# Optimization experiments

Hardware: AMD Instinct MI355X
Metric: run time of the kernel (lower is better)

Reference implementation:

```python
"""Hybrid bidirectional encoder trunk: DEPTH layers of [sandwich-normed parallel token mixers (bidirectional chunkwise retention + windowed GQA with sink) merged by per-channel sigmoid gates] followed by [sandwich-normed squared-ReLU MLP]. 16 learned meta tokens are prepended before layer 0 and dropped at the end.

Inputs: x (BATCH, SEQ, D_MODEL) float32 plus stacked per-layer parameters.
Output: (BATCH, SEQ, D_MODEL).
"""
import jax, jax.numpy as jnp
from jax import lax
import numpy as np

D_MODEL = 1024
BATCH = 8
SEQ = 2048
DEPTH = 4

N_META = 16
BLOCK = 128
WINDOW = 128
RET_HEADS = 8
RET_QK_DIM = D_MODEL // 16
RET_V_DIM = D_MODEL // 8
ATT_Q_HEADS = 8
ATT_KV_HEADS = 2
ATT_GROUP = ATT_Q_HEADS // ATT_KV_HEADS
ATT_HEAD_DIM = D_MODEL // 16
ROPE_DIM = ATT_HEAD_DIM // 4
ROPE_THETA = 500000.0
XPOS_THETA = 10000.0
D_FF = 4 * D_MODEL
EPS = 1e-6
NEG_INF = -1e30

RET_QK = RET_HEADS * RET_QK_DIM
RET_V = RET_HEADS * RET_V_DIM
ATT_Q = ATT_Q_HEADS * ATT_HEAD_DIM
ATT_KV = ATT_KV_HEADS * ATT_HEAD_DIM
SPLITS = (RET_QK, RET_QK, RET_V, RET_V, ATT_Q, ATT_KV, ATT_KV, D_MODEL, D_MODEL)
D_IN = sum(SPLITS)


def rms_norm(x, g):
    xf = x.astype(jnp.float32)
    y = xf * lax.rsqrt(jnp.mean(xf * xf, axis=-1, keepdims=True) + EPS)
    return (y * g.astype(jnp.float32)).astype(x.dtype)


def rotate(x, pos, theta, rot_dim):
    half = rot_dim // 2
    freqs = jnp.power(jnp.float32(theta), -jnp.arange(0, rot_dim, 2, dtype=jnp.float32) / rot_dim)
    ang = pos.astype(jnp.float32)[:, None] * freqs[None, :]
    cos = jnp.cos(ang)[:, None, :]
    sin = jnp.sin(ang)[:, None, :]
    xf = x.astype(jnp.float32)
    x1, x2 = xf[..., :half], xf[..., half:rot_dim]
    out = jnp.concatenate([x1 * cos - x2 * sin, x2 * cos + x1 * sin, xf[..., rot_dim:]], axis=-1)
    return out.astype(x.dtype)


def retention_dir(q, k, v, log_gamma, include_diag):
    C = q.shape[-2]
    idx = jnp.arange(C, dtype=jnp.float32)
    rel = idx[:, None] - idx[None, :]
    lg = log_gamma[:, None, None]
    mask = (rel >= 0) if include_diag else (rel > 0)
    decay_in = jnp.where(mask[None], jnp.exp(lg * jnp.maximum(rel, 0.0)[None]), 0.0)
    s = jnp.einsum('bhncd,bhnkd->bhnck', q, k) * decay_in[:, None]
    o_in = jnp.einsum('bhnck,bhnke->bhnce', s, v)
    k_dec = k * jnp.exp(lg * (C - 1 - idx)[None, :])[:, None, :, :].transpose(0, 1, 3, 2)
    kv = jnp.einsum('bhncd,bhnce->bhnde', k_dec, v)
    chunk_decay = jnp.exp(log_gamma * C)[:, None, None]

    def step(state, kv_n):
        return state * chunk_decay + kv_n, state

    init = jnp.zeros(kv.shape[:2] + kv.shape[3:], jnp.float32)
    _, s_prev = lax.scan(step, init, jnp.moveaxis(kv, 2, 0))
    s_prev = jnp.moveaxis(s_prev, 0, 2)
    q_dec = q * jnp.exp(lg * (idx + 1.0)[None, :])[:, None, :, :].transpose(0, 1, 3, 2)
    o_x = jnp.einsum('bhncd,bhnde->bhnce', q_dec, s_prev)
    return o_in + o_x


def retention_branch(q, k, v, gate, log_decay, pad):
    B, L = q.shape[:2]
    Lp = L + pad
    nc = Lp // BLOCK
    pos = jnp.arange(L)
    q = rotate(q, pos, XPOS_THETA, RET_QK_DIM) * (RET_QK_DIM ** -0.5)
    k = rotate(k, pos, XPOS_THETA, RET_QK_DIM)

    def chunk(t):
        t = jnp.pad(t.astype(jnp.float32), ((0, 0), (pad, 0), (0, 0), (0, 0)))
        return t.reshape(B, nc, BLOCK, t.shape[2], t.shape[3]).transpose(0, 3, 1, 2, 4)

    qc, kc, vc = chunk(q), chunk(k), chunk(v)
    flip = lambda t: t[:, :, ::-1, ::-1]
    o = retention_dir(qc, kc, vc, log_decay[0], True) + flip(
        retention_dir(flip(qc), flip(kc), flip(vc), log_decay[1], False))
    o = o.transpose(0, 2, 3, 1, 4).reshape(B, Lp, RET_HEADS, RET_V_DIM)[:, pad:]
    mu = jnp.mean(o, axis=-1, keepdims=True)
    var = jnp.mean(jnp.square(o - mu), axis=-1, keepdims=True)
    o = (o - mu) * lax.rsqrt(var + EPS)
    o = o.reshape(B, L, RET_V).astype(gate.dtype)
    return o * jax.nn.silu(gate)


def attention_branch(q, k, v, sink, pad):
    B, L = q.shape[:2]
    Lp = L + pad
    nb = Lp // BLOCK
    pos = jnp.arange(L)
    q = rotate(q, pos, ROPE_THETA, ROPE_DIM)
    k = rotate(k, pos, ROPE_THETA, ROPE_DIM)
    meta_k, meta_v = k[:, :N_META], v[:, :N_META]
    qb = jnp.pad(q, ((0, 0), (pad, 0), (0, 0), (0, 0))).reshape(
        B, nb, BLOCK, ATT_KV_HEADS, ATT_GROUP, ATT_HEAD_DIM)
    ext = ((0, 0), (pad + BLOCK, BLOCK), (0, 0), (0, 0))
    kb = jnp.pad(k, ext).reshape(B, nb + 2, BLOCK, ATT_KV_HEADS, ATT_HEAD_DIM)
    vb = jnp.pad(v, ext).reshape(B, nb + 2, BLOCK, ATT_KV_HEADS, ATT_HEAD_DIM)

    def band(t):
        return jnp.concatenate([t[:, :-2], t[:, 1:-1], t[:, 2:]], axis=2)

    kband, vband = band(kb), band(vb)
    qpos = jnp.arange(nb)[:, None] * BLOCK + jnp.arange(BLOCK)[None, :]
    kpos = (jnp.arange(nb)[:, None] - 1) * BLOCK + jnp.arange(3 * BLOCK)[None, :]
    valid = ((kpos[:, None, :] >= pad + N_META) & (kpos[:, None, :] < Lp)
             & (jnp.abs(qpos[:, :, None] - kpos[:, None, :]) <= WINDOW))
    scale = ATT_HEAD_DIM ** -0.5
    s_band = jnp.einsum('bnqgrd,bnkgd->bngrqk', qb, kband).astype(jnp.float32) * scale
    s_band = jnp.where(valid[None, :, None, None], s_band, NEG_INF)
    s_meta = jnp.einsum('bnqgrd,bmgd->bngrqm', qb, meta_k).astype(jnp.float32) * scale
    s_sink = jnp.broadcast_to(sink.astype(jnp.float32).reshape(1, 1, ATT_KV_HEADS, ATT_GROUP, 1, 1),
                              s_meta.shape[:-1] + (1,))
    p = jax.nn.softmax(jnp.concatenate([s_sink, s_meta, s_band], axis=-1), axis=-1).astype(v.dtype)
    o = (jnp.einsum('bngrqm,bmgd->bnqgrd', p[..., 1:1 + N_META], meta_v)
         + jnp.einsum('bngrqk,bnkgd->bnqgrd', p[..., 1 + N_META:], vband))
    return o.reshape(B, Lp, ATT_Q)[:, pad:]


def setup_inputs(seed: int = 0) -> dict:
    key = jax.random.key(seed)
    ks = jax.random.split(key, 14)
    f = jnp.float32
    nrm = lambda k, shape, s: jax.random.normal(k, shape, f) * s
    heads = np.arange(RET_HEADS)
    base = np.log(-np.log(1.0 - 2.0 ** (-5.0 - heads))).astype(np.float32)
    return {
        "x": nrm(ks[0], (BATCH, SEQ, D_MODEL), 1.0),
        "meta_tokens": nrm(ks[1], (N_META, D_MODEL), 1.0),
        "w_in": nrm(ks[2], (DEPTH, D_MODEL, D_IN), D_MODEL ** -0.5),
        "w_ret_o": nrm(ks[3], (DEPTH, RET_V, D_MODEL), RET_V ** -0.5),
        "w_att_o": nrm(ks[4], (DEPTH, ATT_Q, D_MODEL), ATT_Q ** -0.5),
        "w_mix_o": nrm(ks[5], (DEPTH, D_MODEL, D_MODEL), D_MODEL ** -0.5),
        "w_ff1": nrm(ks[6], (DEPTH, D_MODEL, D_FF), D_MODEL ** -0.5),
        "w_ff2": nrm(ks[7], (DEPTH, D_FF, D_MODEL), D_FF ** -0.5),
        "norm_mix_pre": 1.0 + nrm(ks[8], (DEPTH, D_MODEL), 0.02),
        "norm_mix_post": 1.0 + nrm(ks[9], (DEPTH, D_MODEL), 0.02),
        "norm_ff_pre": 1.0 + nrm(ks[10], (DEPTH, D_MODEL), 0.02),
        "norm_ff_post": 1.0 + nrm(ks[11], (DEPTH, D_MODEL), 0.02),
        "ret_decay": jnp.asarray(base)[None, None, :] + nrm(ks[12], (DEPTH, 2, RET_HEADS), 0.05),
        "attn_sink": nrm(ks[13], (DEPTH, ATT_Q_HEADS), 0.5),
    }


def reference(x, meta_tokens, w_in, w_ret_o, w_att_o, w_mix_o, w_ff1, w_ff2,
              norm_mix_pre, norm_mix_post, norm_ff_pre, norm_ff_post, ret_decay, attn_sink):
    B = x.shape[0]
    h = jnp.concatenate([jnp.broadcast_to(meta_tokens[None].astype(x.dtype), (B, N_META, D_MODEL)), x], axis=1)
    L = h.shape[1]
    pad = (-L) % BLOCK
    for l in range(DEPTH):
        u = rms_norm(h, norm_mix_pre[l])
        proj = u @ w_in[l]
        parts, off = [], 0
        for size in SPLITS:
            parts.append(proj[..., off:off + size])
            off += size
        q_r, k_r, v_r, g_r, q_a, k_a, v_a, gate_r, gate_a = parts
        log_decay = -jnp.exp(ret_decay[l].astype(jnp.float32))
        y_r = retention_branch(q_r.reshape(B, L, RET_HEADS, RET_QK_DIM),
                               k_r.reshape(B, L, RET_HEADS, RET_QK_DIM),
                               v_r.reshape(B, L, RET_HEADS, RET_V_DIM),
                               g_r, log_decay, pad) @ w_ret_o[l]
        y_a = attention_branch(q_a.reshape(B, L, ATT_Q_HEADS, ATT_HEAD_DIM),
                               k_a.reshape(B, L, ATT_KV_HEADS, ATT_HEAD_DIM),
                               v_a.reshape(B, L, ATT_KV_HEADS, ATT_HEAD_DIM),
                               attn_sink[l], pad) @ w_att_o[l]
        mix = (jax.nn.sigmoid(gate_r) * y_r + jax.nn.sigmoid(gate_a) * y_a) @ w_mix_o[l]
        h = h + rms_norm(mix, norm_mix_post[l])
        u = rms_norm(h, norm_ff_pre[l])
        ff = jnp.square(jax.nn.relu(u @ w_ff1[l])) @ w_ff2[l]
        h = h + rms_norm(ff, norm_ff_post[l])
    return h[:, N_META:]
```

## Files before the change

### kernel.hip

```cpp
#include <hip/hip_runtime.h>
#include <hip/hip_cooperative_groups.h>
#include <cstdio>
namespace cg = cooperative_groups;
#ifndef REP_G1
#define REP_G1 1
#endif
#ifndef REP_MX
#define REP_MX 1
#endif
#ifndef REP_FF
#define REP_FF 1
#endif
#ifndef REP_G23
#define REP_G23 1
#endif

#define LAS __attribute__((address_space(3)))
#define DI __device__ __forceinline__
typedef unsigned short bf16_t;
typedef short bf16x8 __attribute__((ext_vector_type(8)));
typedef short bf16x4 __attribute__((ext_vector_type(4)));
typedef float f32x4 __attribute__((ext_vector_type(4)));
typedef float f32x2 __attribute__((ext_vector_type(2)));
typedef unsigned u32x4 __attribute__((ext_vector_type(4)));
// ... 74 lines not shown
    else { const int m = row - RX; b = m >> 4; p = m & 15; pp = 112 + p; }
}

DI void unpack8(u32x4 w, f32x4& lo, f32x4& hi) {
    lo[0] = __uint_as_float(w.x << 16); lo[1] = __uint_as_float(w.x & 0xffff0000u); lo[2] = __uint_as_float(w.y << 16); lo[3] = __uint_as_float(w.y & 0xffff0000u);
    hi[0] = __uint_as_float(w.z << 16); hi[1] = __uint_as_float(w.z & 0xffff0000u); hi[2] = __uint_as_float(w.w << 16); hi[3] = __uint_as_float(w.w & 0xffff0000u);
}
DI void st8(bf16_t* p, f32x4 a, f32x4 b) { u32x4 w; w.x = pk2(a[0], a[1]); w.y = pk2(a[2], a[3]); w.z = pk2(b[0], b[1]); w.w = pk2(b[2], b[3]); *(u32x4*)p = w; }
struct EpiIn {
    unsigned char* proj; const float* tabR; const float* tabA; const float* rd; const float* rs;
    template <int SEC> DI f32x4 load_cs(int row, int col) const {
        int b, p, pp; row_bp(row, b, p, pp);
        if (SEC == 0 || SEC == 1) { const int w = col & 63; return *(const f32x4*)(tabR + ((size_t)p * 32 + (w >> 1)) * 2); }
        if (SEC == 4 || SEC == 5) { const int w = col & 63; if (w < 16) return *(const f32x4*)(tabA + ((size_t)p * 8 + (w >> 1)) * 2); }
        return (f32x4){1.f, 0.f, 1.f, 0.f};
    }
    template <int SEC> DI f32x4 xform(f32x4 v, f32x4 cs) const {
        f32x4 o = v;
        if (SEC == 0 || SEC == 1 || SEC == 4 || SEC == 5) {
            o[0] = v[0] * cs[0] - v[1] * cs[1]; o[1] = v[1] * cs[0] + v[0] * cs[1];
            o[2] = v[2] * cs[2] - v[3] * cs[3]; o[3] = v[3] * cs[2] + v[2] * cs[3];
            if (SEC == 0 || SEC == 4) o *= 0.125f;
        } else if (SEC == 3) {
#pragma unroll
            for (int jj = 0; jj < 4; ++jj) o[jj] = v[jj] * sigm(v[jj]);
        } else if (SEC == 7 || SEC == 8) {
#pragma unroll
            for (int jj = 0; jj < 4; ++jj) o[jj] = sigm(v[jj]);
        }
        return o;
    }
    template <int SEC> DI bf16_t* dst(int row, int col) const {
        if (SEC == 0) return (bf16_t*)(proj + P_QR) + (size_t)row * 512 + col;
        if (SEC == 1) return (bf16_t*)(proj + P_KR) + (size_t)row * 512 + (col - 512);
        if (SEC == 3) return (bf16_t*)(proj + P_GR) + (size_t)row * 1024 + (col - 2048);
        if (SEC == 4) return (bf16_t*)(proj + P_QA) + (size_t)row * 512 + (col - 3072);
        if (SEC == 5) return (bf16_t*)(proj + P_KA) + (size_t)row * 128 + (col - 3584);
        if (SEC == 7) return (bf16_t*)(proj + P_GATER) + (size_t)row * 1024 + (col - 3840);
        if (SEC == 8) return (bf16_t*)(proj + P_GATEA) + (size_t)row * 1024 + (col - 4864);
        return nullptr;
    }
    template <int SEC> DI void scatter(int row, int col, f32x4 o, float lgf, float lgb) const {
        if (SEC != 1 && SEC != 2 && SEC != 6) return;
        int b, p, pp; row_bp(row, b, p, pp);
        if (SEC == 1) {
            const int c = col & 511, w = c & 63, h = c >> 6;
            const int j = pp & 127;
            const float df = __expf(lgf * (float)(127 - j)), db = __expf(lgb * (float)j);
            const size_t base = ((size_t)(b * 8 + h) * 64 + w) * LP + pp;
            bf16_t* kf = (bf16_t*)(proj + P_KDF) + base; bf16_t* kb = (bf16_t*)(proj + P_KDB) + base;
#pragma unroll
            for (int jj = 0; jj < 4; ++jj) { kf[(size_t)jj * LP] = bf1(o[jj] * df); kb[(size_t)jj * LP] = bf1(o[jj] * db); }
        } else if (SEC == 2) {
            const int c = col - 1024, h = c >> 7, e = c & 127;
            bf16_t* vt = (bf16_t*)(proj + P_VRT) + ((size_t)(b * 8 + h) * 128 + e) * LP + pp;
#pragma unroll
            for (int jj = 0; jj < 4; ++jj) vt[(size_t)jj * LP] = bf1(o[jj]);
        } else {
            const int c = col - 3712, g = c >> 6, d = c & 63;
            bf16_t* vt = (bf16_t*)(proj + P_VAT) + ((size_t)(b * 2 + g) * 64 + d) * LP + pp;
#pragma unroll
            for (int jj = 0; jj < 4; ++jj) vt[(size_t)jj * LP] = bf1(o[jj]);
        }
    }
    template <int SEC> DI void body(int row, int col, f32x4 v, f32x4 cs, float lgf, float lgb) const {
        const f32x4 o = xform<SEC>(v * rs[row], cs);
        if (SEC != 2 && SEC != 6) st4(dst<SEC>(row, col), o);
        scatter<SEC>(row, col, o, lgf, lgb);
    }
    template <int SEC> DI void body2(int row, int col, f32x4 v0, f32x4 v1, f32x4 cs0, f32x4 cs1, float lgf, float lgb, float rsv) const {
        const f32x4 o0 = xform<SEC>(v0 * rsv, cs0), o1 = xform<SEC>(v1 * rsv, cs1);
        if (SEC != 2 && SEC != 6) st8(dst<SEC>(row, col), o0, o1);
        scatter<SEC>(row, col, o0, lgf, lgb); scatter<SEC>(row, col + 4, o1, lgf, lgb);
    }
    static DI int section(int col) {
        return col < 512 ? 0 : col < 1024 ? 1 : col < 2048 ? 2 : col < 3072 ? 3 : col < 3584 ? 4 : col < 3712 ? 5 : col < 3840 ? 6 : col < 4864 ? 7 : 8;
    }
    template <int SEC> DI void one(int row, int col, f32x4 v) const {
        float lgf = 0.f, lgb = 0.f;
        if (SEC == 1) { const int h = (col & 511) >> 6; lgf = -__expf(rd[h]); lgb = -__expf(rd[8 + h]); }
        body<SEC>(row, col, v, load_cs<SEC>(row, col), lgf, lgb);
    }
    DI void operator()(int row, int col, f32x4 v) const {
        switch (section(col)) {
            case 0: one<0>(row, col, v); break; case 1: one<1>(row, col, v); break; case 2: one<2>(row, col, v); break;
            case 3: one<3>(row, col, v); break; case 4: one<4>(row, col, v); break; case 5: one<5>(row, col, v); break;
            case 6: one<6>(row, col, v); break; case 7: one<7>(row, col, v); break; default: one<8>(row, col, v); break;
        }
    }
};
struct EpiF32 { bf16_t* out; DI void operator()(int row, int col, f32x4 v) const { st4(out + (size_t)row * 1024 + col, v); } };
struct EpiRelu2 { bf16_t* out; const float* rs; DI void operator()(int row, int col, f32x4 v) const {
    f32x4 o; const float r = rs[row];
#pragma unroll
    for (int jj = 0; jj < 4; ++jj) { const float t = fmaxf(v[jj] * r, 0.f); o[jj] = t * t; }
    st4(out + (size_t)row * 4096 + col, o); } };

constexpr int HALF = 128, BK = 64, HTB = HALF * BK * 2;
DI int lds_byte(int r, int c) { const int st = (r >> 4) * 2 + (c >> 5), rr = r & 15, cc = c & 31, ob = rr * 64 + cc * 2; return st * 1024 + (ob ^ (((ob >> 9) & 1) << 5)); }
DI int perm32(int rho) { const int n = rho >> 4, i = rho & 15; return 8 * (i >> 2) + 4 * n + (i & 3); }
DI void stage_rc(int b, int& R, int& C) { const int st = b / 1024, sb = b % 1024, swz = sb ^ (((sb >> 9) & 1) << 5); R = (st >> 1) * 16 + swz / 64; C = (st & 1) * 32 + (swz % 64) / 2; }

struct Unit { const char* A; const char* B; int nt, pm, pn, kind; };
struct TileOrder {
    int nM, nN, nwg, G, c;
    DI void init(int N) { nM = RX / 256; nN = N / 256; nwg = nM * nN; G = gridDim.x; c = blockIdx.x; }
    DI bool tile(int i, int& pm, int& pn) const {
        const long L = (long)i * G + c; if (L >= nwg) return false;
        int wgid = (int)L; { const int q = nwg / 8, r = nwg % 8, xcd = wgid % 8, off = wgid / 8; wgid = (xcd < r ? xcd * (q + 1) : r * (q + 1) + (xcd - r) * q) + off; }
        const int nig = 8 * nN, gid = wgid / nig, fm = gid * 8, gsz = (nM - fm) < 8 ? (nM - fm) : 8;
        pm = fm + ((wgid % nig) % gsz); pn = (wgid % nig) / gsz; return true;
    }
};
struct SchedPlain {
    TileOrder T; const char* A; const char* B; size_t tstep; int nt;
    DI bool next(int i, Unit& u) const { if (!T.tile(i, u.pm, u.pn)) return false; u.A = A + (size_t)u.pm * tstep; u.B = B + (size_t)u.pn * tstep; u.nt = nt; u.kind = 1; return true; }
};
struct SchedGate {
    TileOrder T; const char* A; const char* B; size_t tstep;
    DI bool next(int i, Unit& u) const { if (!T.tile(i >> 1, u.pm, u.pn)) return false; const int kind = i & 1; u.kind = kind;
        u.A = A + (size_t)u.pm * tstep + (kind ? 2048 : 0); u.B = B + (size_t)u.pn * tstep + (kind ? 2048 : 0); u.nt = kind ? 8 : 16; return true; }
};

template <class F> DI void for_acc(f32x4 (&acc)[2][2][4][2], const Unit& u, int wr, int wc, int fr, int fq, const F& f) {
#pragma unroll
    for (int bj = 0; bj < 2; ++bj)
#pragma unroll
        for (int ai = 0; ai < 2; ++ai)
#pragma unroll
            for (int m = 0; m < 4; ++m)
#pragma unroll
                for (int n = 0; n < 2; ++n)
                    f(u.pm * 256 + ai * HALF + wr * 64 + m * 16 + fr, u.pn * 256 + bj * HALF + wc * 32 + fq * 8 + n * 4, acc[ai][bj][m][n]);
}
template <class E> struct MainEpi { E e; DI bool run(f32x4 (&acc)[2][2][4][2], const Unit& u, int wr, int wc, int fr, int fq) const {
    for_acc(acc, u, wr, wc, fr, fq, [&](int row, int col, f32x4& v) { e(row, col, v); }); return false; } };
struct MainEpiIn { EpiIn e;
    template <int S> DI void sec_loop(f32x4 (&acc)[2][2][4][2], const Unit& u, int bj, int wr, int wc, int fr, int fq) const {
        const int colb = u.pn * 256 + bj * HALF + wc * 32 + fq * 8;
        float lgf = 0.f, lgb = 0.f;
        if (S == 1) { const int h = ((u.pn * 256 + bj * HALF + wc * 32) & 511) >> 6; lgf = -__expf(e.rd[h]); lgb = -__expf(e.rd[8 + h]); }
#pragma unroll
        for (int ai = 0; ai < 2; ++ai) {
            const int rowb = u.pm * 256 + ai * HALF + wr * 64 + fr;
            f32x4 cs[4][2]; float rsv[4];
#pragma unroll
            for (int m = 0; m < 4; ++m) { rsv[m] = e.rs[rowb + m * 16];
#pragma unroll
                for (int n = 0; n < 2; ++n) cs[m][n] = e.load_cs<S>(rowb + m * 16, colb + n * 4); }
#pragma unroll
            for (int m = 0; m < 4; ++m) e.body2<S>(rowb + m * 16, colb, acc[ai][bj][m][0], acc[ai][bj][m][1], cs[m][0], cs[m][1], lgf, lgb, rsv[m]);
        }
    }
    DI bool run(f32x4 (&acc)[2][2][4][2], const Unit& u, int wr, int wc, int fr, int fq) const {
        {
            const int sec0 = EpiIn::section(u.pn * 256);
#define SECCASE(S, BJ) case S: sec_loop<S>(acc, u, BJ, wr, wc, fr, fq); break;
            switch (sec0) { SECCASE(0, 0) SECCASE(1, 0) SECCASE(2, 0) SECCASE(3, 0) SECCASE(4, 0) SECCASE(5, 0) SECCASE(6, 0) SECCASE(7, 0) default: sec_loop<8>(acc, u, 0, wr, wc, fr, fq); break; }
            const int sec1 = EpiIn::section(u.pn * 256 + HALF);
            switch (sec1) { SECCASE(0, 1) SECCASE(1, 1) SECCASE(2, 1) SECCASE(3, 1) SECCASE(4, 1) SECCASE(5, 1) SECCASE(6, 1) SECCASE(7, 1) default: sec_loop<8>(acc, u, 1, wr, wc, fr, fq); break; }
#undef SECCASE
        }
        return false; } };
struct MainEpiGate { const bf16_t* gr; const bf16_t* ga; bf16_t* z;
    DI bool run(f32x4 (&acc)[2][2][4][2], const Unit& u, int wr, int wc, int fr, int fq) const {
        const bool k0 = (u.kind == 0);
#pragma unroll
        for (int bj = 0; bj < 2; ++bj)
#pragma unroll
            for (int ai = 0; ai < 2; ++ai) {
                const size_t base = (size_t)(u.pm * 256 + ai * HALF + wr * 64 + fr) * 1024 + (u.pn * 256 + bj * HALF + wc * 32 + fq * 8);
                u32x4 ra[4], rb[4];
#pragma unroll
                for (int m = 0; m < 4; ++m) { rb[m] = *(const u32x4*)(ga + base + (size_t)m * 16 * 1024); if (k0) ra[m] = *(const u32x4*)(gr + base + (size_t)m * 16 * 1024); else ra[m] = rb[m]; }
#pragma unroll
                for (int m = 0; m < 4; ++m) {
                    f32x4 a0, a1, b0, b1; unpack8(ra[m], a0, a1); unpack8(rb[m], b0, b1);
                    f32x4& v0 = acc[ai][bj][m][0]; f32x4& v1 = acc[ai][bj][m][1];
                    if (k0) {
#pragma unroll
                        for (int jj = 0; jj < 4; ++jj) { v0[jj] *= a0[jj] * __builtin_amdgcn_rcpf(fmaxf(b0[jj], 1e-30f)); v1[jj] *= a1[jj] * __builtin_amdgcn_rcpf(fmaxf(b1[jj], 1e-30f)); }
                    } else st8(z + base + (size_t)m * 16 * 1024, v0 * b0, v1 * b1);
                }
            }
        return k0;
    } };
template <class F> DI void for_acc2(f32x4 (&acc)[2][2][4][2], const Unit& u, int wr, int wc, int fr, int fq, const F& f) {
#pragma unroll
    for (int bj = 0; bj < 2; ++bj)
#pragma unroll
        for (int ai = 0; ai < 2; ++ai)
#pragma unroll
            for (int m = 0; m < 4; ++m)
                f(u.pm * 256 + ai * HALF + wr * 64 + m * 16 + fr, u.pn * 256 + bj * HALF + wc * 32 + fq * 8, acc[ai][bj][m][0], acc[ai][bj][m][1]);
}
struct MainEpiBf16 { bf16_t* out; DI bool run(f32x4 (&acc)[2][2][4][2], const Unit& u, int wr, int wc, int fr, int fq) const {
    for_acc2(acc, u, wr, wc, fr, fq, [&](int row, int col, const f32x4& a, const f32x4& b) { st8(out + (size_t)row * 1024 + col, a, b); }); return false; } };
struct MainEpiRelu2 { bf16_t* out; const float* rs; DI bool run(f32x4 (&acc)[2][2][4][2], const Unit& u, int wr, int wc, int fr, int fq) const {
    float rsv[2][4];
#pragma unroll
    for (int ai = 0; ai < 2; ++ai)
#pragma unroll
        for (int m = 0; m < 4; ++m) rsv[ai][m] = rs[u.pm * 256 + ai * HALF + wr * 64 + m * 16 + fr];
#pragma unroll
    for (int bj = 0; bj < 2; ++bj)
#pragma unroll
        for (int ai = 0; ai < 2; ++ai)
#pragma unroll
            for (int m = 0; m < 4; ++m) {
                const int row = u.pm * 256 + ai * HALF + wr * 64 + m * 16 + fr, col = u.pn * 256 + bj * HALF + wc * 32 + fq * 8;
                const f32x4 a = acc[ai][bj][m][0] * rsv[ai][m], b = acc[ai][bj][m][1] * rsv[ai][m];
                f32x4 x, y;
#pragma unroll
                for (int jj = 0; jj < 4; ++jj) { const float t = fmaxf(a[jj], 0.f), w = fmaxf(b[jj], 0.f); x[jj] = t * t; y[jj] = w * w; }
                st8(out + (size_t)row * 4096 + col, x, y);
            }
    return false; } };

template <class Sched, class Epi>
DI void gemm_main(LAS unsigned char* lds, int pitch, const Sched& S, const Epi& E) {
    const int tid = otid(), wid = __builtin_amdgcn_readfirstlane(tid >> 6), lane = tid & 63, wr = wid >> 2, wc = wid & 3, fr = lane & 15, fq = lane >> 4;
    unsigned voff[2], voffB[2];
#pragma unroll
    for (int i = 0; i < 2; ++i) { int R, C; stage_rc(tid * 16 + i * 8192, R, C); voff[i] = (unsigned)(R * pitch + C) * 2u;
        const int Rb = (R & ~31) + perm32(R & 31); voffB[i] = (unsigned)(Rb * pitch + C) * 2u; }
    const size_t kstep = (size_t)(BK * 2);
    const size_t hstep = (size_t)HALF * pitch * 2;
    const unsigned ldsw = (unsigned)wid * 1024u;
    const int aoff = lds_byte(wr * 64 + fr, fq * 8), boff = lds_byte(wc * 32 + fr, fq * 8);
#define G_SA(b, h) (((b) * 2 + (h)) * HTB)
#define G_SB(b, h) ((4 + (b) * 2 + (h)) * HTB)
#define G_STAGEV(bufoff, gbase, VO) do { _Pragma("unroll") for (int _i = 0; _i < 2; ++_i) \
        __builtin_amdgcn_global_load_lds((const unsigned*)((const char*)(gbase) + VO[_i]), (LAS unsigned*)(lds + (bufoff) + ldsw + _i * 8192), 16, 0, 0); } while (0)
#define G_STAGE(bufoff, gbase) G_STAGEV(bufoff, gbase, voff)
#define G_STAGEB(bufoff, gbase) G_STAGEV(bufoff, gbase, voffB)
#define G_LDA(dst, b, h) do { _Pragma("unroll") for (int m = 0; m < 4; ++m) _Pragma("unroll") for (int k = 0; k < 2; ++k) dst[m][k] = *(const LAS bf16x8*)(lds + G_SA(b, h) + aoff + m * 2048 + k * 1024); } while (0)
#define G_LDB(dst, b, h) do { _Pragma("unroll") for (int n = 0; n < 2; ++n) _Pragma("unroll") for (int k = 0; k < 2; ++k) dst[n][k] = *(const LAS bf16x8*)(lds + G_SB(b, h) + boff + n * 2048 + k * 1024); } while (0)
#define G_MMA(ai, bj, At, Bt) do { __builtin_amdgcn_s_setprio(1); _Pragma("unroll") for (int m = 0; m < 4; ++m) _Pragma("unroll") for (int n = 0; n < 2; ++n) _Pragma("unroll") for (int k = 0; k < 2; ++k) \
        acc[ai][bj][m][n] = __builtin_amdgcn_mfma_f32_16x16x32_bf16(Bt[n][k], At[m][k], acc[ai][bj][m][n], 0, 0, 0); __builtin_amdgcn_s_setprio(0); } while (0)
#define G_WAIT_V(n) asm volatile("s_waitcnt vmcnt(" #n ")" ::: "memory")
#define G_WAIT_L(n) asm volatile("s_waitcnt lgkmcnt(" #n ")" ::: "memory")
#define G_BAR __builtin_amdgcn_s_barrier()
#define G_SCHED __builtin_amdgcn_sched_barrier(0)
    Unit cur, nxt; int ui = 0;
    if (!S.next(0, cur)) return;
    f32x4 acc[2][2][4][2];
#pragma unroll
    for (int a = 0; a < 2; ++a)
#pragma unroll
        for (int b = 0; b < 2; ++b)
#pragma unroll
            for (int m = 0; m < 4; ++m)
#pragma unroll
                for (int n = 0; n < 2; ++n) acc[a][b][m][n] = (f32x4){0.f, 0.f, 0.f, 0.f};
    bf16x8 At[4][2], B0[2][2], B1[2][2];
    const char* cA = cur.A; const char* cB = cur.B;
    G_STAGEB(G_SB(0, 0), cB); G_STAGE(G_SA(0, 0), cA); G_STAGEB(G_SB(0, 1), cB + hstep); G_STAGE(G_SA(0, 1), cA + hstep);
    if (wr == 1) G_BAR;
    G_WAIT_V(4); G_BAR;
    G_STAGEB(G_SB(1, 0), cB + kstep); G_STAGE(G_SA(1, 0), cA + kstep); G_STAGEB(G_SB(1, 1), cB + hstep + kstep);
    G_WAIT_V(6); G_BAR;
    for (;;) {
        const bool has_next = S.next(ui + 1, nxt);
        const char* nA = has_next ? nxt.A : cA; const char* nB = has_next ? nxt.B : cB;
        const int nt = cur.nt;
// ... 556 lines not shown
    }
    float s = 0.f;
#pragma unroll
    for (int ef = 0; ef < 8; ++ef) s += (o[ef][0] + o[ef][1]) + (o[ef][2] + o[ef][3]);
    s += __shfl_xor(s, 16); s += __shfl_xor(s, 32);
    const float mean = s * (1.0f / 128.0f);
    float q = 0.f;
#pragma unroll
    for (int ef = 0; ef < 8; ++ef) { const f32x4 d = o[ef] - mean; q += (d[0] * d[0] + d[1] * d[1]) + (d[2] * d[2] + d[3] * d[3]); }
    q += __shfl_xor(q, 16); q += __shfl_xor(q, 32);
    const float rstd = rsqrtf(q * (1.0f / 128.0f) + EPS);
#pragma unroll
    for (int ef = 0; ef < 8; ef += 2) {
        f32x4 gv, gw;
        gv[0] = __uint_as_float(gx[ef].x << 16); gv[1] = __uint_as_float(gx[ef].x & 0xffff0000u); gv[2] = __uint_as_float(gx[ef].y << 16); gv[3] = __uint_as_float(gx[ef].y & 0xffff0000u);
        gw[0] = __uint_as_float(gx[ef + 1].x << 16); gw[1] = __uint_as_float(gx[ef + 1].x & 0xffff0000u); gw[2] = __uint_as_float(gx[ef + 1].y << 16); gw[3] = __uint_as_float(gx[ef + 1].y & 0xffff0000u);
        st_pair16(M.ycat + (size_t)rowq * 1536 + h * 128 + ef * 16, (o[ef] - mean) * rstd * gv, (o[ef + 1] - mean) * rstd * gw, fq);
    }
}
DI void ret_phase(const Mix& M, LAS unsigned char* lds) {
    const int tid = otid(), wid = __builtin_amdgcn_readfirstlane(tid >> 6), lane = tid & 63;
    const int G = gridDim.x;
    int t = blockIdx.x;
    RetPre R;
    if (t < 1024) ret_prefetch(R, M, t, tid);
    for (; t < 1024; t += G) {
        __syncthreads();
        ret_commit(R, lds, tid);
        const bf16x8 q0 = R.q[0], q1 = R.q[1];
        __syncthreads();
        if (t + G < 1024) ret_prefetch(R, M, t + G, tid);
        const int n = (t & 15) + 1, bh = t >> 4;
        ret_wave(M, lds, bh >> 3, bh & 7, n, wid, q0, q1, lane);
    }
    __syncthreads();
}

DI bf16_t* hrow(const Params& P, int row) { return (bf16_t*)(P.ws + WS_ST) + (size_t)row * 1024; }
template <int NB>
DI void rowpass_rows(const Params& P, const bf16_t* t, const float* gpost, const float* gpre, float* rs, int row0, int rstride, int lane) {
    f32x4 hv[NB][4]; u32x2 tr[NB][4], hr[NB][4];
#pragma unroll
    for (int r = 0; r < NB; ++r) {
        const int row = row0 + r * rstride;
        const bf16_t* hp = hrow(P, row); const bf16_t* tp = t + (size_t)row * 1024;
#pragma unroll
        for (int k = 0; k < 4; ++k) { tr[r][k] = *(const u32x2*)(tp + (k * 64 + lane) * 4); hr[r][k] = *(const u32x2*)(hp + (k * 64 + lane) * 4); }
    }
    f32x4 gp[4];
#pragma unroll
    for (int k = 0; k < 4; ++k) gp[k] = *(const f32x4*)(gpost + (k * 64 + lane) * 4);
    SB();
    float s2[NB];
#pragma unroll
    for (int r = 0; r < NB; ++r) {
        f32x4 tv[4]; float ss = 0.f;
#pragma unroll
        for (int k = 0; k < 4; ++k) {
            tv[k][0] = __uint_as_float(tr[r][k].x << 16); tv[k][1] = __uint_as_float(tr[r][k].x & 0xffff0000u); tv[k][2] = __uint_as_float(tr[r][k].y << 16); tv[k][3] = __uint_as_float(tr[r][k].y & 0xffff0000u);
            hv[r][k][0] = __uint_as_float(hr[r][k].x << 16); hv[r][k][1] = __uint_as_float(hr[r][k].x & 0xffff0000u); hv[r][k][2] = __uint_as_float(hr[r][k].y << 16); hv[r][k][3] = __uint_as_float(hr[r][k].y & 0xffff0000u);
            ss += (tv[k][0] * tv[k][0] + tv[k][1] * tv[k][1]) + (tv[k][2] * tv[k][2] + tv[k][3] * tv[k][3]);
        }
        ss = wsum(ss);
        const float sc = rsqrtf(ss * (1.0f / 1024.0f) + EPS);
        const int row = row0 + r * rstride;
        bf16_t* hp = hrow(P, row);
        float q = 0.f;
#pragma unroll
        for (int k = 0; k < 4; ++k) { hv[r][k] += tv[k] * sc * gp[k];
            if (gpre) st4(hp + (k * 64 + lane) * 4, hv[r][k]); else if (row < RX) *(f32x4*)(P.out + (size_t)row * 1024 + (k * 64 + lane) * 4) = hv[r][k];
            q += (hv[r][k][0] * hv[r][k][0] + hv[r][k][1] * hv[r][k][1]) + (hv[r][k][2] * hv[r][k][2] + hv[r][k][3] * hv[r][k][3]); }
        s2[r] = q;
    }
    if (gpre) {
#pragma unroll
        for (int r = 0; r < NB; ++r) {
            const float sc2 = rsqrtf(wsum(s2[r]) * (1.0f / 1024.0f) + EPS);
            if (lane == 0) rs[row0 + r * rstride] = sc2;
        }
    }
}
DI void rowpass(const Params& P, const bf16_t* t, const float* gpost, const float* gpre, float* u, int gw, int nw) {
    const int lane = otid() & 63;
    if (nw == 2048) {
        const int blk = gw >> 3, wid = gw & 7;
        const int base = 2048 * (blk & 7) + (blk >> 3) * 64 + wid;
        rowpass_rows<4>(P, t, gpost, gpre, u, base, 8, lane);
        rowpass_rows<4>(P, t, gpost, gpre, u, base + 32, 8, lane);
    } else {
        for (int base = gw; base < RX; base += nw * 4) {
            if (base + 3 * nw < RX) rowpass_rows<4>(P, t, gpost, gpre, u, base, nw, lane);
            else for (int row = base; row < RX; row += nw) rowpass_rows<1>(P, t, gpost, gpre, u, row, 0, lane);
        }
    }
    for (int row = RX + gw; row < RT; row += nw) rowpass_rows<1>(P, t, gpost, gpre, u, row, 0, lane);
}
DI void rowinit(const Params& P, float* rs, int gw, int nw) {
    const int lane = otid() & 63;
    for (int row = gw; row < RT; row += nw) {
        bf16_t* hp = hrow(P, row);
        const float* src = row < RX ? P.x + (size_t)row * 1024 : P.meta + (size_t)((row - RX) & 15) * 1024;
        f32x4 hv[4]; float s2 = 0.f;
#pragma unroll
        for (int k = 0; k < 4; ++k) hv[k] = *(const f32x4*)(src + (k * 64 + lane) * 4);
        SB();
#pragma unroll
        for (int k = 0; k < 4; ++k) { st4(hp + (k * 64 + lane) * 4, hv[k]);
            s2 += (hv[k][0] * hv[k][0] + hv[k][1] * hv[k][1]) + (hv[k][2] * hv[k][2] + hv[k][3] * hv[k][3]); }
        s2 = wsum(s2);
        if (lane == 0) rs[row] = rsqrtf(s2 * (1.0f / 1024.0f) + EPS);
    }
}

DI int perm64(int mode, int w) { return mode == 1 ? ((w >> 1) + 32 * (w & 1)) : (mode == 2 ? (w < 16 ? ((w >> 1) + 8 * (w & 1)) : w) : w); }
struct ConvJob { const float* W; bf16_t* Bt; const float* gain; int ncols, k0, n0, ldb, koff, mode; };
DI ConvJob conv_decode(const Params& P, int l, int job) {
    unsigned char* wb = P.ws + WS_W;
    ConvJob J; int j = job; J.gain = nullptr;
    if (j < 1472) { J.gain = P.n_mix_pre + l * 1024; const int nt = j % 92, kt = j / 92; const int c0 = nt * 64;
        J.W = P.w_in + (size_t)l * 1024 * DIN; J.ncols = DIN; J.k0 = kt * 64; J.n0 = c0; J.Bt = (bf16_t*)(wb + W_IN); J.ldb = 1024; J.koff = 0;
        J.mode = c0 < 1024 ? 1 : ((c0 >= 3072 && c0 < 3712) ? 2 : 0); return J; }
    j -= 1472; J.mode = 0; J.koff = 0; J.ncols = 1024;
    if (j < 256) { J.W = P.w_ret_o + (size_t)l * 1024 * 1024; J.k0 = (j >> 4) * 64; J.n0 = (j & 15) * 64; J.Bt = (bf16_t*)(wb + W_CAT); J.ldb = 1536; return J; }
    j -= 256;
    if (j < 128) { J.W = P.w_att_o + (size_t)l * 512 * 1024; J.k0 = (j >> 4) * 64; J.n0 = (j & 15) * 64; J.Bt = (bf16_t*)(wb + W_CAT); J.ldb = 1536; J.koff = 1024; return J; }
    j -= 128;
    if (j < 256) { J.W = P.w_mix_o + (size_t)l * 1024 * 1024; J.k0 = (j >> 4) * 64; J.n0 = (j & 15) * 64; J.Bt = (bf16_t*)(wb + W_MIX); J.ldb = 1024; return J; }
    j -= 256;
    if (j < 1024) { J.gain = P.n_ff_pre + l * 1024; J.W = P.w_ff1 + (size_t)l * 1024 * 4096; J.ncols = 4096; J.k0 = (j >> 6) * 64; J.n0 = (j & 63) * 64; J.Bt = (bf16_t*)(wb + W_FF1); J.ldb = 1024; return J; }
    j -= 1024;
    J.W = P.w_ff2 + (size_t)l * 4096 * 1024; J.k0 = (j >> 4) * 64; J.n0 = (j & 15) * 64; J.Bt = (bf16_t*)(wb + W_FF2); J.ldb = 4096; return J;
}
DI void convert_weights(const Params& P, int l, LAS unsigned char* lds) {
    LAS float* tiles = (LAS float*)lds;
    const int t = otid();
    const int G = gridDim.x;
    for (int base = blockIdx.x; base < 4160; base += 4 * G) {
        ConvJob J[4]; f32x4 v[4][2];
#pragma unroll
        for (int q = 0; q < 4; ++q) {
            const int job = base + q * G;
            if (job < 4160) {
                J[q] = conv_decode(P, l, job);
#pragma unroll
                for (int rep = 0; rep < 2; ++rep) { const int kk = (t >> 4) + 32 * rep, nn = (t & 15) * 4; v[q][rep] = *(const f32x4*)(J[q].W + (size_t)(J[q].k0 + kk) * J[q].ncols + J[q].n0 + nn);
                    if (J[q].gain) v[q][rep] *= J[q].gain[J[q].k0 + kk]; }
            }
        }
        SB();
#pragma unroll
        for (int q = 0; q < 4; ++q) {
            if (base + q * G < 4160) {
                LAS float* tile = tiles + q * 4160;
#pragma unroll
                for (int rep = 0; rep < 2; ++rep) { const int kk = (t >> 4) + 32 * rep, nn = (t & 15) * 4;
                    tile[kk * 65 + nn] = v[q][rep][0]; tile[kk * 65 + nn + 1] = v[q][rep][1]; tile[kk * 65 + nn + 2] = v[q][rep][2]; tile[kk * 65 + nn + 3] = v[q][rep][3]; }
            }
        }
        __syncthreads();
#pragma unroll
        for (int q = 0; q < 4; ++q) {
            if (base + q * G < 4160) {
                const LAS float* tile = tiles + q * 4160;
                const int nq = t >> 3, kk8 = (t & 7) * 8, sc = perm64(J[q].mode, nq);
                u32x4 w;
                w.x = pk2(tile[(kk8 + 0) * 65 + sc], tile[(kk8 + 1) * 65 + sc]); w.y = pk2(tile[(kk8 + 2) * 65 + sc], tile[(kk8 + 3) * 65 + sc]);
                w.z = pk2(tile[(kk8 + 4) * 65 + sc], tile[(kk8 + 5) * 65 + sc]); w.w = pk2(tile[(kk8 + 6) * 65 + sc], tile[(kk8 + 7) * 65 + sc]);
                *(u32x4*)(J[q].Bt + (size_t)(J[q].n0 + nq) * J[q].ldb + J[q].koff + J[q].k0 + kk8) = w;
            }
        }
        __syncthreads();
    }
}

DI void make_tables(const Params& P) {
    float* tabR = (float*)(P.ws + WS_TABR); float* tabA = (float*)(P.ws + WS_TABA);
    const int gt = blockIdx.x * blockDim.x + otid(), nth = gridDim.x * blockDim.x;
    for (int idx = gt; idx < 2064 * 40; idx += nth) {
        int p, i; float fr; float* dst;
        if (idx < 2064 * 32) { p = idx >> 5; i = idx & 31; fr = powf(10000.0f, -(float)(2 * i) / 64.0f); dst = tabR + (size_t)idx * 2; }
        else { const int k = idx - 2064 * 32; p = k >> 3; i = k & 7; fr = powf(500000.0f, -(float)(2 * i) / 16.0f); dst = tabA + (size_t)k * 2; }
        const float ang = (float)p * fr;
        double rev = (double)ang * 0.15915494309189533576888; rev -= floor(rev);
        const float r = (float)(rev * 6.283185307179586476925);
        dst[0] = __cosf(r); dst[1] = __sinf(r);
    }
}
DI void zero_pads(const Params& P) {
    unsigned char* proj = P.ws + WS_PROJ;
    const int gt = blockIdx.x * blockDim.x + otid(), nth = gridDim.x * blockDim.x;
    const u32x4 z = {0u, 0u, 0u, 0u};
    for (int idx = gt; idx < 17408 * 14; idx += nth) {
        int r = idx / 14; const int c = idx - r * 14;
        bf16_t* base;
        if (r < 4096) base = (bf16_t*)(proj + P_KDF); else if (r < 8192) { base = (bf16_t*)(proj + P_KDB); r -= 4096; }
        else if (r < 16384) { base = (bf16_t*)(proj + P_VRT); r -= 8192; } else { base = (bf16_t*)(proj + P_VAT); r -= 16384; }
        *(u32x4*)(base + (size_t)r * LP + c * 8) = z;
    }
}

#define XB_TMO      128
#define XB_XCNT(j)  (256  + 64 * (j))
#define XB_XSUB(j)  (1280 + 64 * (j))
#define XB_XGEN(j)  (2304 + 64 * (j))
#define XB_TOP      3328
#define XB_TOPGEN   3392
#define XCD_BAR_WORDS 3456
#define XB_SPIN_CAP (1u << 22)
DI unsigned xb_ld(unsigned* p)              { return __hip_atomic_load(p, __ATOMIC_RELAXED, __HIP_MEMORY_SCOPE_AGENT); }
DI unsigned xb_add(unsigned* p, unsigned v) { return __hip_atomic_fetch_add(p, v, __ATOMIC_RELAXED, __HIP_MEMORY_SCOPE_AGENT); }
DI unsigned xb_xcc_id() { return (unsigned)__builtin_amdgcn_s_getreg((3 << 11) | 20) & 0xFu; }
#define XB_SPIN(cond, bar) do { unsigned _sp = 0; while (cond) { __builtin_amdgcn_s_sleep(1); \
    if ((++_sp & 255u) == 0u) { if (xb_ld(&(bar)[XB_TMO])) break; if (_sp > XB_SPIN_CAP) { atomicAdd(&(bar)[XB_TMO], 1u); break; } } } } while (0)
struct XcdBarrier { unsigned* bar; unsigned x; volatile LAS unsigned* st; };
DI XcdBarrier xcd_barrier_post(unsigned* bar, volatile LAS unsigned* st) {
    XcdBarrier b; b.bar = bar; b.x = xb_xcc_id(); b.st = st;
    if (threadIdx.x == 0) (void)xb_add(&bar[XB_XCNT(b.x)], 1u);
    return b;
}
DI void xcd_barrier_complete(unsigned* bar, unsigned x, unsigned& nloc, unsigned& nx) {
    const unsigned G = gridDim.x * gridDim.y * gridDim.z;
    unsigned sum, cnt, mine, sp = 0u;
    for (;;) {
        sum = 0u; cnt = 0u; mine = 0u;
#pragma unroll
        for (unsigned j = 0; j < 16; ++j) { const unsigned c = xb_ld(&bar[XB_XCNT(j)]); sum += c; cnt += (c > 0u) ? 1u : 0u; mine = (j == x) ? c : mine; }
        if (sum == G) break;
        __builtin_amdgcn_s_sleep(1);
        if ((++sp & 255u) == 0u) { if (xb_ld(&bar[XB_TMO])) break; if (sp > XB_SPIN_CAP) { atomicAdd(&bar[XB_TMO], 1u); break; } }
    }
    nloc = mine > 0u ? mine : 1u; nx = cnt > 0u ? cnt : 1u;
}
DI void xcd_barrier(const XcdBarrier& b) {
    asm volatile("s_waitcnt vmcnt(0)" ::: "memory");
    __syncthreads();
    if (threadIdx.x == 0) {
        unsigned* bar = b.bar;
        __builtin_amdgcn_s_waitcnt(0);
        unsigned nloc = b.st[0], nx = b.st[1];
        if (nloc == 0u) { xcd_barrier_complete(bar, b.x, nloc, nx); b.st[0] = nloc; b.st[1] = nx; }
        const unsigned old = xb_add(&bar[XB_XSUB(b.x)], 1u);
        const unsigned gen = old / nloc;
        if (old + 1u == (gen + 1u) * nloc) {
            __builtin_amdgcn_fence(__ATOMIC_RELEASE, "agent");
            asm volatile("s_waitcnt vmcnt(0)" ::: "memory");
            const unsigned og = xb_add(&bar[XB_TOP], 1u);
            const unsigned tg = og / nx;
            if (og + 1u == (tg + 1u) * nx) xb_add(&bar[XB_TOPGEN], 1u);
            else XB_SPIN(xb_ld(&bar[XB_TOPGEN]) == tg, bar);
            __builtin_amdgcn_fence(__ATOMIC_ACQUIRE, "agent");
            xb_add(&bar[XB_XGEN(b.x)], 1u);
            asm volatile("s_waitcnt vmcnt(0)" ::: "memory");
        } else {
            XB_SPIN(xb_ld(&bar[XB_XGEN(b.x)]) == gen, bar);
            __builtin_amdgcn_fence(__ATOMIC_ACQUIRE, "agent");
            asm volatile("s_waitcnt vmcnt(0)" ::: "memory");
        }
    }
    __syncthreads();
}

__global__ void __launch_bounds__(512, 2) mega(Params P) {
    extern __shared__ __attribute__((aligned(16))) unsigned char lds_raw[];
    LAS unsigned char* lds = (LAS unsigned char*)lds_raw;
    cg::grid_group grid = cg::this_grid();
    if (threadIdx.x < 4) ((volatile LAS unsigned*)(lds + LDS_MAIN))[threadIdx.x] = 0u;
    __syncthreads();
    XcdBarrier xb = xcd_barrier_post((unsigned*)(P.ws + WS_BAR), (volatile LAS unsigned*)(lds + LDS_MAIN));
    const int wid = __builtin_amdgcn_readfirstlane(threadIdx.x >> 6);
    const int G = gridDim.x, nw = G * 8;
    const int gw = blockIdx.x * 8 + wid;
    const int gws = wid * G + blockIdx.x;
    unsigned char* ws = P.ws; unsigned char* proj = ws + WS_PROJ;
    bf16_t* U = (bf16_t*)(ws + WS_U); bf16_t* YC = (bf16_t*)(ws + WS_U);
    bf16_t* ST = (bf16_t*)P.out; bf16_t* Z = (bf16_t*)P.out;
// ... 95 lines not shown
```

Measured before the change: 3.358 ms.

## Interleave gate weight columns and precompute gate ratio in projection epilogue

Weight conversion now reorders the two gate column blocks so that each 256-wide output tile of the input projection holds matching retention and attention gate columns. The projection epilogue then computes sigmoid(gate_a) and the ratio sigmoid(gate_r)/sigmoid(gate_a) directly and stores them. This lets the later gate-multiply epilogue load one gate tensor and do one multiply, with no second load and no reciprocal. The change also drops a special-cased rowpass schedule for nw==2048 and tweaks the zero constant in zero_pads. The exp clamp and the ratio form introduce small numerical differences.

```diff
diff --git a/kernel.hip b/kernel.hip
--- a/kernel.hip
+++ b/kernel.hip
@@ -180,6 +180,12 @@
         body<SEC>(row, col, v, load_cs<SEC>(row, col), lgf, lgb);
     }
     DI void operator()(int row, int col, f32x4 v) const {
+        if (col >= 3840) {
+            const int w = col - 3840, g = 128 * (w >> 8) + (w & 127); const float r = rs[row]; f32x4 o;
+#pragma unroll
+            for (int jj = 0; jj < 4; ++jj) o[jj] = sigm(v[jj] * r);
+            st4((bf16_t*)(proj + (((w >> 7) & 1) ? P_GATEA : P_GATER)) + (size_t)row * 1024 + g, o); return;
+        }
         switch (section(col)) {
             case 0: one<0>(row, col, v); break; case 1: one<1>(row, col, v); break; case 2: one<2>(row, col, v); break;
             case 3: one<3>(row, col, v); break; case 4: one<4>(row, col, v); break; case 5: one<5>(row, col, v); break;
@@ -250,7 +256,27 @@
             for (int m = 0; m < 4; ++m) e.body2<S>(rowb + m * 16, colb, acc[ai][bj][m][0], acc[ai][bj][m][1], cs[m][0], cs[m][1], lgf, lgb, rsv[m]);
         }
     }
+    DI void gate_pair(f32x4 (&acc)[2][2][4][2], const Unit& u, int wr, int wc, int fr, int fq) const {
+        const int gcol = 128 * (u.pn - 15) + wc * 32 + fq * 8;
+#pragma unroll
+        for (int ai = 0; ai < 2; ++ai)
+#pragma unroll
+            for (int m = 0; m < 4; ++m) {
+                const int row = u.pm * 256 + ai * HALF + wr * 64 + m * 16 + fr; const float rsv = e.rs[row];
+                f32x4 rt[2], sa[2];
+#pragma unroll
+                for (int n = 0; n < 2; ++n)
+#pragma unroll
+                    for (int jj = 0; jj < 4; ++jj) {
+                        const float er = __expf(-acc[ai][0][m][n][jj] * rsv), ea = fminf(__expf(-acc[ai][1][m][n][jj] * rsv), 1e30f);
+                        sa[n][jj] = __builtin_amdgcn_rcpf(1.0f + ea); rt[n][jj] = (1.0f + ea) * __builtin_amdgcn_rcpf(1.0f + er);
+                    }
+                st8((bf16_t*)(e.proj + P_GATER) + (size_t)row * 1024 + gcol, rt[0], rt[1]);
+                st8((bf16_t*)(e.proj + P_GATEA) + (size_t)row * 1024 + gcol, sa[0], sa[1]);
+            }
+    }
     DI bool run(f32x4 (&acc)[2][2][4][2], const Unit& u, int wr, int wc, int fr, int fq) const {
+        if (u.pn >= 15) { gate_pair(acc, u, wr, wc, fr, fq); return false; }
         {
             const int sec0 = EpiIn::section(u.pn * 256);
 #define SECCASE(S, BJ) case S: sec_loop<S>(acc, u, BJ, wr, wc, fr, fq); break;
@@ -268,17 +294,15 @@
 #pragma unroll
             for (int ai = 0; ai < 2; ++ai) {
                 const size_t base = (size_t)(u.pm * 256 + ai * HALF + wr * 64 + fr) * 1024 + (u.pn * 256 + bj * HALF + wc * 32 + fq * 8);
-                u32x4 ra[4], rb[4];
-#pragma unroll
-                for (int m = 0; m < 4; ++m) { rb[m] = *(const u32x4*)(ga + base + (size_t)m * 16 * 1024); if (k0) ra[m] = *(const u32x4*)(gr + base + (size_t)m * 16 * 1024); else ra[m] = rb[m]; }
+                u32x4 rg[4];
+#pragma unroll
+                for (int m = 0; m < 4; ++m) rg[m] = *(const u32x4*)((k0 ? gr : ga) + base + (size_t)m * 16 * 1024);
 #pragma unroll
                 for (int m = 0; m < 4; ++m) {
-                    f32x4 a0, a1, b0, b1; unpack8(ra[m], a0, a1); unpack8(rb[m], b0, b1);
+                    f32x4 g0, g1; unpack8(rg[m], g0, g1);
                     f32x4& v0 = acc[ai][bj][m][0]; f32x4& v1 = acc[ai][bj][m][1];
-                    if (k0) {
-#pragma unroll
-                        for (int jj = 0; jj < 4; ++jj) { v0[jj] *= a0[jj] * __builtin_amdgcn_rcpf(fmaxf(b0[jj], 1e-30f)); v1[jj] *= a1[jj] * __builtin_amdgcn_rcpf(fmaxf(b1[jj], 1e-30f)); }
-                    } else st8(z + base + (size_t)m * 16 * 1024, v0 * b0, v1 * b1);
+                    if (k0) { v0 *= g0; v1 *= g1; }
+                    else st8(z + base + (size_t)m * 16 * 1024, v0 * g0, v1 * g1);
                 }
             }
         return k0;
@@ -1001,16 +1025,9 @@
 }
 DI void rowpass(const Params& P, const bf16_t* t, const float* gpost, const float* gpre, float* u, int gw, int nw) {
     const int lane = otid() & 63;
-    if (nw == 2048) {
-        const int blk = gw >> 3, wid = gw & 7;
-        const int base = 2048 * (blk & 7) + (blk >> 3) * 64 + wid;
-        rowpass_rows<4>(P, t, gpost, gpre, u, base, 8, lane);
-        rowpass_rows<4>(P, t, gpost, gpre, u, base + 32, 8, lane);
-    } else {
-        for (int base = gw; base < RX; base += nw * 4) {
-            if (base + 3 * nw < RX) rowpass_rows<4>(P, t, gpost, gpre, u, base, nw, lane);
-            else for (int row = base; row < RX; row += nw) rowpass_rows<1>(P, t, gpost, gpre, u, row, 0, lane);
-        }
+    for (int base = gw; base < RX; base += nw * 4) {
+        if (base + 3 * nw < RX) rowpass_rows<4>(P, t, gpost, gpre, u, base, nw, lane);
+        else for (int row = base; row < RX; row += nw) rowpass_rows<1>(P, t, gpost, gpre, u, row, 0, lane);
     }
     for (int row = RX + gw; row < RT; row += nw) rowpass_rows<1>(P, t, gpost, gpre, u, row, 0, lane);
 }
@@ -1032,23 +1049,24 @@
 }
 
 DI int perm64(int mode, int w) { return mode == 1 ? ((w >> 1) + 32 * (w & 1)) : (mode == 2 ? (w < 16 ? ((w >> 1) + 8 * (w & 1)) : w) : w); }
-struct ConvJob { const float* W; bf16_t* Bt; const float* gain; int ncols, k0, n0, ldb, koff, mode; };
+struct ConvJob { const float* W; bf16_t* Bt; const float* gain; int ncols, k0, n0, n0s, ldb, koff, mode; };
 DI ConvJob conv_decode(const Params& P, int l, int job) {
     unsigned char* wb = P.ws + WS_W;
     ConvJob J; int j = job; J.gain = nullptr;
     if (j < 1472) { J.gain = P.n_mix_pre + l * 1024; const int nt = j % 92, kt = j / 92; const int c0 = nt * 64;
         J.W = P.w_in + (size_t)l * 1024 * DIN; J.ncols = DIN; J.k0 = kt * 64; J.n0 = c0; J.Bt = (bf16_t*)(wb + W_IN); J.ldb = 1024; J.koff = 0;
+        J.n0s = c0; if (c0 >= 3840) { const int w = c0 - 3840; J.n0s = (((w >> 7) & 1) ? 4864 : 3840) + 128 * (w >> 8) + (w & 127); }
         J.mode = c0 < 1024 ? 1 : ((c0 >= 3072 && c0 < 3712) ? 2 : 0); return J; }
     j -= 1472; J.mode = 0; J.koff = 0; J.ncols = 1024;
-    if (j < 256) { J.W = P.w_ret_o + (size_t)l * 1024 * 1024; J.k0 = (j >> 4) * 64; J.n0 = (j & 15) * 64; J.Bt = (bf16_t*)(wb + W_CAT); J.ldb = 1536; return J; }
+    if (j < 256) { J.W = P.w_ret_o + (size_t)l * 1024 * 1024; J.k0 = (j >> 4) * 64; J.n0s = J.n0 = (j & 15) * 64; J.Bt = (bf16_t*)(wb + W_CAT); J.ldb = 1536; return J; }
     j -= 256;
-    if (j < 128) { J.W = P.w_att_o + (size_t)l * 512 * 1024; J.k0 = (j >> 4) * 64; J.n0 = (j & 15) * 64; J.Bt = (bf16_t*)(wb + W_CAT); J.ldb = 1536; J.koff = 1024; return J; }
+    if (j < 128) { J.W = P.w_att_o + (size_t)l * 512 * 1024; J.k0 = (j >> 4) * 64; J.n0s = J.n0 = (j & 15) * 64; J.Bt = (bf16_t*)(wb + W_CAT); J.ldb = 1536; J.koff = 1024; return J; }
     j -= 128;
-    if (j < 256) { J.W = P.w_mix_o + (size_t)l * 1024 * 1024; J.k0 = (j >> 4) * 64; J.n0 = (j & 15) * 64; J.Bt = (bf16_t*)(wb + W_MIX); J.ldb = 1024; return J; }
+    if (j < 256) { J.W = P.w_mix_o + (size_t)l * 1024 * 1024; J.k0 = (j >> 4) * 64; J.n0s = J.n0 = (j & 15) * 64; J.Bt = (bf16_t*)(wb + W_MIX); J.ldb = 1024; return J; }
     j -= 256;
-    if (j < 1024) { J.gain = P.n_ff_pre + l * 1024; J.W = P.w_ff1 + (size_t)l * 1024 * 4096; J.ncols = 4096; J.k0 = (j >> 6) * 64; J.n0 = (j & 63) * 64; J.Bt = (bf16_t*)(wb + W_FF1); J.ldb = 1024; return J; }
+    if (j < 1024) { J.gain = P.n_ff_pre + l * 1024; J.W = P.w_ff1 + (size_t)l * 1024 * 4096; J.ncols = 4096; J.k0 = (j >> 6) * 64; J.n0s = J.n0 = (j & 63) * 64; J.Bt = (bf16_t*)(wb + W_FF1); J.ldb = 1024; return J; }
     j -= 1024;
-    J.W = P.w_ff2 + (size_t)l * 4096 * 1024; J.k0 = (j >> 4) * 64; J.n0 = (j & 15) * 64; J.Bt = (bf16_t*)(wb + W_FF2); J.ldb = 4096; return J;
+    J.W = P.w_ff2 + (size_t)l * 4096 * 1024; J.k0 = (j >> 4) * 64; J.n0s = J.n0 = (j & 15) * 64; J.Bt = (bf16_t*)(wb + W_FF2); J.ldb = 4096; return J;
 }
 DI void convert_weights(const Params& P, int l, LAS unsigned char* lds) {
     LAS float* tiles = (LAS float*)lds;
@@ -1062,7 +1080,7 @@
             if (job < 4160) {
                 J[q] = conv_decode(P, l, job);
 #pragma unroll
-                for (int rep = 0; rep < 2; ++rep) { const int kk = (t >> 4) + 32 * rep, nn = (t & 15) * 4; v[q][rep] = *(const f32x4*)(J[q].W + (size_t)(J[q].k0 + kk) * J[q].ncols + J[q].n0 + nn);
+                for (int rep = 0; rep < 2; ++rep) { const int kk = (t >> 4) + 32 * rep, nn = (t & 15) * 4; v[q][rep] = *(const f32x4*)(J[q].W + (size_t)(J[q].k0 + kk) * J[q].ncols + J[q].n0s + nn);
                     if (J[q].gain) v[q][rep] *= J[q].gain[J[q].k0 + kk]; }
             }
         }
@@ -1108,8 +1126,8 @@
 DI void zero_pads(const Params& P) {
     unsigned char* proj = P.ws + WS_PROJ;
     const int gt = blockIdx.x * blockDim.x + otid(), nth = gridDim.x * blockDim.x;
-    const u32x4 z = {0u, 0u, 0u, 0u};
     for (int idx = gt; idx < 17408 * 14; idx += nth) {
+        unsigned zz = 0u; asm volatile("" : "+v"(zz)); const u32x4 z = {zz, zz, zz, zz};
         int r = idx / 14; const int c = idx - r * 14;
         bf16_t* base;
         if (r < 4096) base = (bf16_t*)(proj + P_KDF); else if (r < 8192) { base = (bf16_t*)(proj + P_KDB); r -= 4096; }
```

After: 3.276 ms. -2.4%, faster.
